# Kernel optimization log

Hardware: AMD Instinct MI355X
Metric: run time of the kernel (lower is better)

Reference implementation:

```python
"""One layer of a hybrid autoregressive decoder trunk with parallel gated token mixers.

Layer (pre-norm, plain residual adds):
  n   = RMSNorm(h)
  one combined projection n @ w_in -> [q_A | k_A | v_A | q_B | k_B | v_B | gate_A | gate_B]
  A: LongNet-style dilated sliding-window attention (8 heads, partial rotary on the
     first quarter of head dims, theta=500000); each head attends under the three
     (window, dilation) patterns (128,1), (512,4), (2048,16) over keys gathered by
     stride, outputs combined by their softmax denominators.
  B: stick-breaking attention (8 heads, no positional encoding, strictly causal),
     swept in 128-query blocks.
  y = (sigmoid(gate_A) * (o_A @ w_up_a) + sigmoid(gate_B) * (o_B @ w_up_b)) @ w_out
  h = h + y
  h = h + MemoryCrossAttention(RMSNorm(h), RMSNorm(mem))   (4 heads, 256 memory tokens)
  h = h + SwiGLU(RMSNorm(h))
Final RMSNorm.

Inputs:  x (BATCH, SEQ, D_MODEL) f32, mem (BATCH, 256, D_MODEL) f32,
         positions (BATCH, SEQ) int32, per-layer weights stacked on a leading DEPTH axis.
Output:  (BATCH, SEQ, D_MODEL).
"""
import jax, jax.numpy as jnp
from jax import lax
import numpy as np

D_MODEL = 1024
BATCH = 16
SEQ = 2048
DEPTH = 1

HEAD_DIM = 64
N_HEADS_DIL = 8
N_HEADS_SB = 8
DIL_WIDTH = N_HEADS_DIL * HEAD_DIM
SB_WIDTH = N_HEADS_SB * HEAD_DIM
DIL_PATTERNS = ((128, 1), (512, 4), (2048, 16))
BLOCK = 128
ROPE_THETA = 500000.0
ROPE_DIM = HEAD_DIM // 4
N_MEM = 256
N_HEADS_MEM = 4
MEM_HEAD_DIM = 128
MEM_WIDTH = N_HEADS_MEM * MEM_HEAD_DIM
D_FF = -(-(8 * D_MODEL) // (3 * 256)) * 256
IN_COLS = 3 * DIL_WIDTH + 3 * SB_WIDTH + 2 * D_MODEL
RMS_EPS = 1e-6
MAX_POS_OFFSET = 1024


def _rmsnorm(x, g):
    xf = x.astype(jnp.float32)
    y = xf * lax.rsqrt(jnp.mean(xf * xf, axis=-1, keepdims=True) + RMS_EPS)
    return (y * g.astype(jnp.float32)).astype(x.dtype)


def _partial_rope(x, positions):
    half = ROPE_DIM // 2
    inv_freq = ROPE_THETA ** (-jnp.arange(half, dtype=jnp.float32) / half)
    ang = positions.astype(jnp.float32)[:, None, :, None] * inv_freq
    cos, sin = jnp.cos(ang), jnp.sin(ang)
    xf = x.astype(jnp.float32)
    x1, x2 = xf[..., :half], xf[..., half:ROPE_DIM]
    out = jnp.concatenate([x1 * cos - x2 * sin, x2 * cos + x1 * sin, xf[..., ROPE_DIM:]], axis=-1)
    return out.astype(x.dtype)


def _dilated_pattern(q, k, v, window, dilation):
    """Causal dilated sliding window: query t reads t - j*dilation, j = 0..window/dilation.
    Keys are gathered by stride: positions t = m*dilation + r form residue streams r,
    inside which this is a banded window of window/dilation previous keys plus self.
    Returns normalised output (B,H,S,hd) f32 and log softmax denominator (B,H,S) f32."""
    B, H, S, hd = q.shape
    L = S // dilation
    n_back = window // dilation
    C = BLOCK
    nb = -(-L // C)
    Lp = nb * C

    def to_stream(t):
        t = t.reshape(B, H, L, dilation, hd).transpose(0, 1, 3, 2, 4)
        t = jnp.pad(t, ((0, 0), (0, 0), (0, 0), (0, Lp - L), (0, 0)))
        return t.reshape(B, H, dilation, nb, C, hd)

    def with_prev(t):
        prev = jnp.pad(t, ((0, 0), (0, 0), (0, 0), (1, 0), (0, 0), (0, 0)))[:, :, :, :-1]
        return jnp.concatenate([prev, t], axis=4)

    qs = to_stream(q)
    kb = with_prev(to_stream(k))
    vb = with_prev(to_stream(v)).astype(jnp.float32)
    s = jnp.einsum('bhrnqd,bhrnkd->bhrnqk', qs, kb,
                   preferred_element_type=jnp.float32) * (hd ** -0.5)
    i = jnp.arange(C)[:, None]
    j = jnp.arange(2 * C)[None, :]
    dist = C + i - j
    band = (dist >= 0) & (dist <= n_back)
    in_cur = j >= C
    blk = jnp.arange(nb)[:, None, None]
    valid = band[None] & ((blk > 0) | in_cur[None])
    s = jnp.where(valid, s, -jnp.inf)
    m = jnp.max(s, axis=-1, keepdims=True)
    p = jnp.exp(s - m)
    den = jnp.sum(p, axis=-1)
    o = jnp.einsum('bhrnqk,bhrnkd->bhrnqd', p, vb) / den[..., None]
    lse = m[..., 0] + jnp.log(den)

    def from_stream(t):
        rest = t.shape[5:]
        t = t.reshape((B, H, dilation, Lp) + rest)[:, :, :, :L]
        t = jnp.moveaxis(t, 2, 3)
        return t.reshape((B, H, S) + rest)

    return from_stream(o), from_stream(lse)


def _dilated_attention(q, k, v):
    outs, lses = [], []
    for window, dilation in DIL_PATTERNS:
        o, lse = _dilated_pattern(q, k, v, window, dilation)
        outs.append(o)
        lses.append(lse)
    alpha = jax.nn.softmax(jnp.stack(lses, axis=0), axis=0)
    return jnp.einsum('gbhs,gbhsd->bhsd', alpha, jnp.stack(outs, axis=0))


def _stick_breaking(q, k, v):
    """A[t,s] = sigmoid(z_ts) * prod_{s<j<t} (1 - sigmoid(z_tj)), s < t; o_t = sum_s A[t,s] v_s."""
    B, H, S, hd = q.shape
    nb = S // BLOCK
    qb = q.reshape(B, H, nb, BLOCK, hd).transpose(2, 0, 1, 3, 4)
    vf = v.astype(jnp.float32)
    kpos = jnp.arange(S)

    def block(args):
        qi, bi = args
        z = jnp.einsum('bhqd,bhkd->bhqk', qi, k,
                       preferred_element_type=jnp.float32) * (hd ** -0.5)
        qpos = bi * BLOCK + jnp.arange(BLOCK)
        strict = kpos[None, :] < qpos[:, None]
        log1m = jnp.where(strict, jax.nn.log_sigmoid(-z), 0.0)
        between = lax.cumsum(log1m, axis=3, reverse=True) - log1m
        a = jnp.where(strict, jnp.exp(jax.nn.log_sigmoid(z) + between), 0.0)
        return jnp.einsum('bhqk,bhkd->bhqd', a, vf)

    o = lax.map(block, (qb, jnp.arange(nb)))
    return o.transpose(1, 2, 0, 3, 4).reshape(B, H, S, hd)


def _memory_attention(hn, mem_n, w_q, w_kv, w_o):
    B, S, _ = hn.shape
    q = (hn @ w_q).reshape(B, S, N_HEADS_MEM, MEM_HEAD_DIM)
    kv = mem_n @ w_kv
    k = kv[..., :MEM_WIDTH].reshape(B, N_MEM, N_HEADS_MEM, MEM_HEAD_DIM)
    v = kv[..., MEM_WIDTH:].reshape(B, N_MEM, N_HEADS_MEM, MEM_HEAD_DIM)
    s = jnp.einsum('bshd,bmhd->bhsm', q, k,
                   preferred_element_type=jnp.float32) * (MEM_HEAD_DIM ** -0.5)
    p = jax.nn.softmax(s, axis=-1)
    o = jnp.einsum('bhsm,bmhd->bshd', p, v.astype(jnp.float32))
    return o.reshape(B, S, MEM_WIDTH).astype(hn.dtype) @ w_o


def _swiglu(n, w_gate, w_up, w_down):
    return (jax.nn.silu(n @ w_gate) * (n @ w_up)) @ w_down


def setup_inputs(seed: int = 0) -> dict:
    key = jax.random.key(seed)
    ks = jax.random.split(key, 20)

    def w(k, shape):
        return jax.random.normal(k, shape, jnp.float32) * (shape[-2] ** -0.5)

    def gain(k, shape):
        return 1.0 + 0.01 * jax.random.normal(k, shape, jnp.float32)

    x = jax.random.normal(ks[0], (BATCH, SEQ, D_MODEL), jnp.float32)
    mem = jax.random.normal(ks[1], (BATCH, N_MEM, D_MODEL), jnp.float32)
    offs = jax.random.randint(ks[2], (BATCH, 1), 0, MAX_POS_OFFSET, dtype=jnp.int32)
    positions = offs + jnp.arange(SEQ, dtype=jnp.int32)[None, :]
    return {
        "x": x,
        "mem": mem,
        "positions": positions,
        "g_mix": gain(ks[3], (DEPTH, D_MODEL)),
        "w_in": w(ks[4], (DEPTH, D_MODEL, IN_COLS)),
        "w_up_a": w(ks[5], (DEPTH, DIL_WIDTH, D_MODEL)),
        "w_up_b": w(ks[6], (DEPTH, SB_WIDTH, D_MODEL)),
        "w_out": w(ks[7], (DEPTH, D_MODEL, D_MODEL)),
        "g_mem_q": gain(ks[8], (DEPTH, D_MODEL)),
        "g_mem_kv": gain(ks[9], (DEPTH, D_MODEL)),
        "w_q_mem": w(ks[10], (DEPTH, D_MODEL, MEM_WIDTH)),
        "w_kv_mem": w(ks[11], (DEPTH, D_MODEL, 2 * MEM_WIDTH)),
        "w_o_mem": w(ks[12], (DEPTH, MEM_WIDTH, D_MODEL)),
        "g_ffn": gain(ks[13], (DEPTH, D_MODEL)),
        "w_ffn_gate": w(ks[14], (DEPTH, D_MODEL, D_FF)),
        "w_ffn_up": w(ks[15], (DEPTH, D_MODEL, D_FF)),
        "w_ffn_down": w(ks[16], (DEPTH, D_FF, D_MODEL)),
        "g_final": gain(ks[17], (D_MODEL,)),
    }


def reference(x, mem, positions, g_mix, w_in, w_up_a, w_up_b, w_out, g_mem_q, g_mem_kv,
              w_q_mem, w_kv_mem, w_o_mem, g_ffn, w_ffn_gate, w_ffn_up, w_ffn_down, g_final):
    B, S, _ = x.shape
    split_at = list(np.cumsum([DIL_WIDTH, DIL_WIDTH, DIL_WIDTH,
                               SB_WIDTH, SB_WIDTH, SB_WIDTH, D_MODEL]))

    def heads(t, nh):
        return t.reshape(B, S, nh, HEAD_DIM).transpose(0, 2, 1, 3)

    def merge(t):
        return t.transpose(0, 2, 1, 3).reshape(B, S, -1).astype(x.dtype)

    h = x
    for l in range(DEPTH):
        n = _rmsnorm(h, g_mix[l])
        proj = n @ w_in[l]
        qa, ka, va, qb, kb, vb, gate_a, gate_b = jnp.split(proj, split_at, axis=-1)
        qa = _partial_rope(heads(qa, N_HEADS_DIL), positions)
        ka = _partial_rope(heads(ka, N_HEADS_DIL), positions)
        o_a = merge(_dilated_attention(qa, ka, heads(va, N_HEADS_DIL)))
        o_b = merge(_stick_breaking(heads(qb, N_HEADS_SB), heads(kb, N_HEADS_SB),
                                    heads(vb, N_HEADS_SB)))
        mixed = (jax.nn.sigmoid(gate_a) * (o_a @ w_up_a[l])
                 + jax.nn.sigmoid(gate_b) * (o_b @ w_up_b[l]))
        h = h + mixed @ w_out[l]
        h = h + _memory_attention(_rmsnorm(h, g_mem_q[l]), _rmsnorm(mem, g_mem_kv[l]),
                                  w_q_mem[l], w_kv_mem[l], w_o_mem[l])
        h = h + _swiglu(_rmsnorm(h, g_ffn[l]), w_ffn_gate[l], w_ffn_up[l], w_ffn_down[l])
    return _rmsnorm(h, g_final)
```

## Files before the change

### kernel.hip

```cpp
#include <hip/hip_runtime.h>
#include <hip/hip_cooperative_groups.h>
#include <cstdio>
namespace cg = cooperative_groups;

#define LAS __attribute__((address_space(3)))
typedef unsigned short bf16_t;
typedef short bf16x8 __attribute__((ext_vector_type(8)));
typedef float f32x4 __attribute__((ext_vector_type(4)));
typedef unsigned u32x4 __attribute__((ext_vector_type(4)));
typedef unsigned u32x2 __attribute__((ext_vector_type(2)));

constexpr int BATCH = 16, SEQ = 2048, DM = 1024, T = BATCH * SEQ;
constexpr int HD = 64, NHA = 8, NHB = 8;
constexpr int INC = 5120;
constexpr int C_QA = 0, C_KA = 512, C_VA = 1024, C_QB = 1536, C_KB = 2048, C_VB = 2560, C_GA = 3072, C_GB = 4096;
constexpr int NMEM = 256, MEMW = 512, DFF = 2816;
constexpr float EPS = 1e-6f;

constexpr size_t MiB = 1ull << 20;
constexpr size_t WS_WIN = 0, WS_WUPA = 10 * MiB, WS_WUPB = 11 * MiB, WS_WOUT = 12 * MiB, WS_WQM = 14 * MiB, WS_WKVM = 15 * MiB,
                 WS_WOM = 17 * MiB, WS_WGU = 18 * MiB, WS_WDN = 29 * MiB, WS_MEMN = 36 * MiB, WS_KVM = 44 * MiB,
                 WS_SS1 = 52 * MiB, WS_SS2 = 54 * MiB, WS_SS3 = 56 * MiB, WS_ROPE = 58 * MiB, WS_BAR = 60 * MiB;
constexpr size_t WS_R1 = 64 * MiB;
constexpr size_t WS_PROJ = 128 * MiB;
constexpr size_t WS_H1 = 128 * MiB, WS_H1B = 256 * MiB, WS_QM = 320 * MiB, WS_OM = 352 * MiB, WS_H2 = 384 * MiB, WS_ACT = 128 * MiB;
constexpr size_t WS_OA = 448 * MiB, WS_OB = 480 * MiB;
constexpr size_t WS_END = 512 * MiB;

struct Params {
    const float* x; const float* mem; const int* pos; const float* g_mix; const float* w_in; const float* w_up_a; const float* w_up_b; const float* w_out;
    const float* g_mem_q; const float* g_mem_kv; const float* w_q_mem; const float* w_kv_mem; const float* w_o_mem; const float* g_ffn;
    const float* w_ffn_gate; const float* w_ffn_up; const float* w_ffn_down; const float* g_final;
    float* out; unsigned char* ws;
};

typedef float f32x2 __attribute__((ext_vector_type(2)));
typedef __bf16 bf16v2 __attribute__((ext_vector_type(2)));
__device__ __forceinline__ unsigned pk_bf16(float lo, float hi) { f32x2 v = {lo, hi}; bf16v2 r = __builtin_convertvector(v, bf16v2); return __builtin_bit_cast(unsigned, r); }
__device__ __forceinline__ bf16_t f2bf(float f) { return (bf16_t)(pk_bf16(f, 0.f) & 0xffffu); }
__device__ __forceinline__ float bf2f(bf16_t b) { return __uint_as_float(((unsigned)b) << 16); }
__device__ __forceinline__ float bflo(unsigned u) { return __uint_as_float(u << 16); }
__device__ __forceinline__ float bfhi(unsigned u) { return __uint_as_float(u & 0xffff0000u); }
__device__ __forceinline__ float wave_sum(float v) {
#pragma unroll
    for (int o = 1; o < 64; o <<= 1) v += __shfl_xor(v, o);
    return v;
}
__device__ __forceinline__ float sigmoidf_(float x) { return 1.f / (1.f + __expf(-x)); }
__device__ __forceinline__ float rstd_of(const float* ss, int row) {
    const f32x4* p = (const f32x4*)(ss + (size_t)row * 16);
    f32x4 a = p[0], b = p[1], c = p[2], d = p[3];
    float s = ((a[0] + a[1]) + (a[2] + a[3])) + ((b[0] + b[1]) + (b[2] + b[3])) + ((c[0] + c[1]) + (c[2] + c[3])) + ((d[0] + d[1]) + (d[2] + d[3]));
    return rsqrtf(s * (1.f / DM) + EPS);
}


#define XB_TMO      128
#define XB_XCNT(j)  (256  + 64 * (j))
#define XB_XSUB(j)  (1280 + 64 * (j))
#define XB_XGEN(j)  (2304 + 64 * (j))
#define XB_TOP      3328
#define XB_TOPGEN   3392
#define XCD_BAR_WORDS 3456
#define XB_SPIN_CAP (1u << 18)
__device__ __forceinline__ unsigned xb_ld(unsigned* p)              { return __hip_atomic_load(p, __ATOMIC_RELAXED, __HIP_MEMORY_SCOPE_AGENT); }
__device__ __forceinline__ unsigned xb_add(unsigned* p, unsigned v) { return __hip_atomic_fetch_add(p, v, __ATOMIC_RELAXED, __HIP_MEMORY_SCOPE_AGENT); }
__device__ __forceinline__ unsigned xb_xcc_id() { return (unsigned)__builtin_amdgcn_s_getreg((3 << 11) | 20) & 0xFu; }
#define XB_SPIN(cond, bar) do { unsigned _sp = 0; while (cond) { __builtin_amdgcn_s_sleep(1); \
    if ((++_sp & 255u) == 0u) { if (xb_ld(&(bar)[XB_TMO])) break; if (_sp > XB_SPIN_CAP) { atomicAdd(&(bar)[XB_TMO], 1u); break; } } } } while (0)
struct XcdBarrier { unsigned* bar; unsigned x; volatile LAS unsigned* st; };
__device__ __forceinline__ XcdBarrier xcd_barrier_post(unsigned* bar, volatile LAS unsigned* st) {
    XcdBarrier b; b.bar = bar; b.x = xb_xcc_id(); b.st = st;
    if (threadIdx.x == 0) (void)xb_add(&bar[XB_XCNT(b.x)], 1u);
    return b;
}
__device__ __forceinline__ void xcd_barrier_complete(unsigned* bar, unsigned x, unsigned& nloc, unsigned& nx) {
    const unsigned G = gridDim.x * gridDim.y * gridDim.z;
    unsigned sum, cnt, mine, sp = 0u;
    for (;;) {
        sum = 0u; cnt = 0u; mine = 0u;
#pragma unroll
        for (unsigned j = 0; j < 16; ++j) { const unsigned c = xb_ld(&bar[XB_XCNT(j)]); sum += c; cnt += (c > 0u) ? 1u : 0u; mine = (j == x) ? c : mine; }
        if (sum == G) break;
        __builtin_amdgcn_s_sleep(1);
        if ((++sp & 255u) == 0u) { if (xb_ld(&bar[XB_TMO])) break; if (sp > XB_SPIN_CAP) { atomicAdd(&bar[XB_TMO], 1u); break; } }
    }
    nloc = mine > 0u ? mine : 1u; nx = cnt > 0u ? cnt : 1u;
}
__device__ __forceinline__ void xcd_barrier(const XcdBarrier& b) {
    asm volatile("s_waitcnt vmcnt(0)" ::: "memory");
    __syncthreads();
    if (threadIdx.x == 0) {
        unsigned* bar = b.bar;
        __builtin_amdgcn_s_waitcnt(0);
        unsigned nloc = b.st[0], nx = b.st[1];
        if (nloc == 0u) { xcd_barrier_complete(bar, b.x, nloc, nx); b.st[0] = nloc; b.st[1] = nx; }
        const unsigned old = xb_add(&bar[XB_XSUB(b.x)], 1u);
        const unsigned gen = old / nloc;
        if (old + 1u == (gen + 1u) * nloc) {
            __builtin_amdgcn_fence(__ATOMIC_RELEASE, "agent");
            asm volatile("s_waitcnt vmcnt(0)" ::: "memory");
            const unsigned og = xb_add(&bar[XB_TOP], 1u);
            const unsigned tg = og / nx;
            if (og + 1u == (tg + 1u) * nx) xb_add(&bar[XB_TOPGEN], 1u);
            else XB_SPIN(xb_ld(&bar[XB_TOPGEN]) == tg, bar);
            __builtin_amdgcn_fence(__ATOMIC_ACQUIRE, "agent");
            xb_add(&bar[XB_XGEN(b.x)], 1u);
            asm volatile("s_waitcnt vmcnt(0)" ::: "memory");
        } else {
            XB_SPIN(xb_ld(&bar[XB_XGEN(b.x)]) == gen, bar);
            __builtin_amdgcn_fence(__ATOMIC_ACQUIRE, "agent");
            asm volatile("s_waitcnt vmcnt(0)" ::: "memory");
        }
    }
    __syncthreads();
}

namespace pg8 {
constexpr int BM = 256, BK = 64, HALF = 128, HTB = HALF * BK * 2, STAGE_BYTES = 8 * HTB, NXCD = 8, WGM = 8;
__host__ __device__ __forceinline__ int lds_byte(int r, int c) { const int st = (r >> 4) * 2 + (c >> 5), rr = r & 15, cc = c & 31, ob = rr * 64 + cc * 2; return st * 1024 + (ob ^ (((ob >> 9) & 1) << 5)); }
__host__ __device__ __forceinline__ void stage_rc(int b, int& R, int& C) { const int st = b / 1024, sb = b % 1024, swz = sb ^ (((sb >> 9) & 1) << 5); R = (st >> 1) * 16 + swz / 64; C = (st & 1) * 32 + (swz % 64) / 2; }
__host__ __device__ __forceinline__ int perm32(int rho) { const int n = rho >> 4, i = rho & 15; return 8 * (i >> 2) + 4 * n + (i & 3); }
struct Unit { int pm, pn; };
struct Gemm { const bf16_t* A; const bf16_t* Bt; int M, N, K; };
struct StaticOrder {
    int nM, nN, nwg, G, c;
    __host__ __device__ void init(int M, int N, int G_, int c_) { nM = M / BM; nN = N / BM; nwg = nM * nN; G = G_; c = c_; }
    __host__ __device__ bool next(int i, Unit& u) const {
        const long L = (long)i * G + c; if (L >= nwg) return false;
        int wgid = (int)L; { const int q = nwg / NXCD, r = nwg % NXCD, xcd = wgid % NXCD, off = wgid / NXCD; wgid = (xcd < r ? xcd * (q + 1) : r * (q + 1) + (xcd - r) * q) + off; }
        const int nig = WGM * nN, gid = wgid / nig, fm = gid * WGM, gsz = (nM - fm) < WGM ? (nM - fm) : WGM;
        u.pm = fm + ((wgid % nig) % gsz); u.pn = (wgid % nig) / gsz; return true;
    }
};

template <class Epi>
__device__ __forceinline__ void gemm_phase(LAS unsigned char* lds, const Gemm g, const StaticOrder& S, const Epi& E) {
    int tid = threadIdx.x; asm volatile("" : "+v"(tid));
    const int wid = __builtin_amdgcn_readfirstlane(tid >> 6), lane = tid & 63, wr = wid >> 2, wc = wid & 3, fr = lane & 15, fq = lane >> 4;
    const int K = g.K, nt = K / BK;
    unsigned voffA[2], voffB[2];
#pragma unroll
    for (int i = 0; i < 2; ++i) { int R, C; stage_rc(tid * 16 + i * 8192, R, C); const int Rb = Epi::PERM ? ((R & ~31) + perm32(R & 31)) : R;
        voffA[i] = (unsigned)(R * K + C) * 2u; voffB[i] = (unsigned)(Rb * K + C) * 2u; }
    const size_t kstep = (size_t)(BK * 2);
    const size_t hstep = (size_t)HALF * K * 2;
    const size_t tstep = 2 * hstep;
    const unsigned ldsw = (unsigned)wid * 1024u;
    const int aoff = lds_byte(wr * 64 + fr, fq * 8), boff = lds_byte(wc * 32 + fr, fq * 8);
#define PG8_SA(b, h) (((b) * 2 + (h)) * HTB)
#define PG8_SB(b, h) ((4 + (b) * 2 + (h)) * HTB)
#define PG8_STAGE(bufoff, gbase, voff) do { _Pragma("unroll") for (int _i = 0; _i < 2; ++_i) \
        __builtin_amdgcn_global_load_lds((const unsigned*)((const char*)(gbase) + (voff)[_i]), (LAS unsigned*)(lds + (bufoff) + ldsw + _i * 8192), 16, 0, 0); } while (0)
#define PG8_LDA(dst, b, h) do { _Pragma("unroll") for (int m = 0; m < 4; ++m) _Pragma("unroll") for (int k = 0; k < 2; ++k) dst[m][k] = *(const LAS bf16x8*)(lds + PG8_SA(b, h) + aoff + m * 2048 + k * 1024); } while (0)
#define PG8_LDB(dst, b, h) do { _Pragma("unroll") for (int n = 0; n < 2; ++n) _Pragma("unroll") for (int k = 0; k < 2; ++k) dst[n][k] = *(const LAS bf16x8*)(lds + PG8_SB(b, h) + boff + n * 2048 + k * 1024); } while (0)
#define PG8_MMA(ai, bj, At, Bt) do { __builtin_amdgcn_s_setprio(1); _Pragma("unroll") for (int m = 0; m < 4; ++m) _Pragma("unroll") for (int n = 0; n < 2; ++n) _Pragma("unroll") for (int k = 0; k < 2; ++k) \
        acc[ai][bj][m][n] = __builtin_amdgcn_mfma_f32_16x16x32_bf16(Bt[n][k], At[m][k], acc[ai][bj][m][n], 0, 0, 0); __builtin_amdgcn_s_setprio(0); } while (0)
#define PG8_WAIT_V(n) asm volatile("s_waitcnt vmcnt(" #n ")" ::: "memory")
#define PG8_WAIT_L(n) asm volatile("s_waitcnt lgkmcnt(" #n ")" ::: "memory")
#define PG8_BAR __builtin_amdgcn_s_barrier()
#define PG8_SCHED __builtin_amdgcn_sched_barrier(0)
    Unit cur, nxt; int ui = 0;
    if (!S.next(0, cur)) return;
    f32x4 acc[2][2][4][2];
#pragma unroll
    for (int a = 0; a < 2; ++a)
#pragma unroll
        for (int b = 0; b < 2; ++b)
#pragma unroll
            for (int m = 0; m < 4; ++m)
#pragma unroll
                for (int n = 0; n < 2; ++n) acc[a][b][m][n] = (f32x4){0.f, 0.f, 0.f, 0.f};
    bf16x8 At[4][2], B0[2][2], B1[2][2];
    const char* cA = (const char*)g.A + (size_t)cur.pm * tstep; const char* cB = (const char*)g.Bt + (size_t)cur.pn * tstep;
    PG8_STAGE(PG8_SB(0, 0), cB, voffB); PG8_STAGE(PG8_SA(0, 0), cA, voffA); PG8_STAGE(PG8_SB(0, 1), cB + hstep, voffB); PG8_STAGE(PG8_SA(0, 1), cA + hstep, voffA);
    if (wr == 1) PG8_BAR;
    PG8_WAIT_V(4); PG8_BAR;
    PG8_STAGE(PG8_SB(1, 0), cB + kstep, voffB); PG8_STAGE(PG8_SA(1, 0), cA + kstep, voffA); PG8_STAGE(PG8_SB(1, 1), cB + hstep + kstep, voffB);
    PG8_WAIT_V(6); PG8_BAR;
    for (;;) {
        const bool has_next = S.next(ui + 1, nxt);
        const char* nA = has_next ? (const char*)g.A + (size_t)nxt.pm * tstep : cA; const char* nB = has_next ? (const char*)g.Bt + (size_t)nxt.pn * tstep : cB;
        for (int t = 0; t < nt; t += 2) {
            const bool last = (t == nt - 2);
            const char* a1 = cA + (size_t)(t + 1) * kstep;
            const char* a2 = last ? nA : cA + (size_t)(t + 2) * kstep; const char* b2 = last ? nB : cB + (size_t)(t + 2) * kstep;
            const char* a3 = a2 + kstep; const char* b3 = b2 + kstep;
            if constexpr (Epi::HAS_MID) { if (t == nt / 2) E.mid(acc, cur, wr, wc, fr, fq); }
            PG8_LDB(B0, 0, 0); PG8_SCHED; PG8_LDA(At, 0, 0); PG8_STAGE(PG8_SA(1, 1), a1 + hstep, voffA);
            PG8_WAIT_L(8); PG8_BAR; PG8_WAIT_L(0); PG8_MMA(0, 0, At, B0); PG8_BAR; PG8_SCHED;
            PG8_LDB(B1, 0, 1); PG8_STAGE(PG8_SB(0, 0), b2, voffB);
            PG8_BAR; PG8_WAIT_L(0); PG8_MMA(0, 1, At, B1); PG8_BAR;
            PG8_LDA(At, 0, 1); PG8_STAGE(PG8_SA(0, 0), a2, voffA);
            PG8_BAR; PG8_WAIT_L(0); PG8_MMA(1, 0, At, B0); PG8_BAR; PG8_SCHED;
            PG8_STAGE(PG8_SB(0, 1), b2 + hstep, voffB);
            PG8_WAIT_V(6); PG8_BAR; PG8_MMA(1, 1, At, B1); PG8_BAR;
            PG8_LDB(B0, 1, 0); PG8_SCHED; PG8_LDA(At, 1, 0); PG8_STAGE(PG8_SA(0, 1), a2 + hstep, voffA);
            PG8_WAIT_L(8); PG8_BAR; PG8_WAIT_L(0); PG8_MMA(0, 0, At, B0); PG8_BAR; PG8_SCHED;
            PG8_LDB(B1, 1, 1); PG8_STAGE(PG8_SB(1, 0), b3, voffB);
            PG8_BAR; PG8_WAIT_L(0); PG8_MMA(0, 1, At, B1); PG8_BAR;
            PG8_LDA(At, 1, 1); PG8_STAGE(PG8_SA(1, 0), a3, voffA);
            PG8_BAR; PG8_WAIT_L(0); PG8_MMA(1, 0, At, B0); PG8_BAR; PG8_SCHED;
            PG8_STAGE(PG8_SB(1, 1), b3 + hstep, voffB);
            PG8_WAIT_V(6); PG8_BAR; PG8_MMA(1, 1, At, B1); PG8_BAR;
        }
        E(acc, cur, wr, wc, fr, fq);
        if (!has_next) break;
#pragma unroll
        for (int a = 0; a < 2; ++a)
#pragma unroll
            for (int b = 0; b < 2; ++b)
#pragma unroll
                for (int m = 0; m < 4; ++m)
#pragma unroll
                    for (int n = 0; n < 2; ++n) acc[a][b][m][n] = (f32x4){0.f, 0.f, 0.f, 0.f};
        cur = nxt; cA = nA; cB = nB; ++ui;
    }
    PG8_WAIT_V(0);
    if (wr == 0) PG8_BAR;
    PG8_BAR;
#undef PG8_SA
#undef PG8_SB
#undef PG8_STAGE
#undef PG8_LDA
#undef PG8_LDB
#undef PG8_MMA
#undef PG8_WAIT_V
#undef PG8_WAIT_L
#undef PG8_BAR
#undef PG8_SCHED
}
}
using pg8::Unit; using pg8::Gemm;

struct EpiBf16 {
    static constexpr bool PERM = true, HAS_MID = false;
    bf16_t* O; int ldc; const float* ss; int sig_from; const float* rope; int rope_below; int qkv_tiles; bf16_t* gates;
    __device__ __forceinline__ void operator()(const f32x4 (&acc)[2][2][4][2], const Unit& u, int wr, int wc, int fr, int fq) const {
        const int row0 = u.pm * 256 + wr * 64 + fr, col0 = u.pn * 256 + wc * 32 + 8 * fq;
        const bool sig = u.pn >= sig_from;
#pragma unroll
        for (int ai = 0; ai < 2; ++ai)
#pragma unroll
            for (int m = 0; m < 4; ++m) {
                const int row = row0 + ai * 128 + m * 16;
                const float rs = ss ? rstd_of(ss, row) : 1.f;
#pragma unroll
                for (int bj = 0; bj < 2; ++bj) {
                    f32x4 v0 = acc[ai][bj][m][0] * rs, v1 = acc[ai][bj][m][1] * rs;
                    if (sig) {
#pragma unroll
                        for (int j = 0; j < 4; ++j) { v0[j] = sigmoidf_(v0[j]); v1[j] = sigmoidf_(v1[j]); }
                    }
                    if (u.pn < rope_below && (wc & 1) == 0) {
                        f32x4 p0, p1;
#pragma unroll
                        for (int j = 0; j < 4; ++j) { p0[j] = __shfl_xor(v0[j], 16); p1[j] = __shfl_xor(v1[j], 16); }
                        if (fq < 2) {
                            const f32x4 c0 = *(const f32x4*)(rope + (size_t)row * 16), c1 = *(const f32x4*)(rope + (size_t)row * 16 + 4);
                            f32x4 s0 = *(const f32x4*)(rope + (size_t)row * 16 + 8), s1 = *(const f32x4*)(rope + (size_t)row * 16 + 12);
                            if (fq == 0) { s0 = -s0; s1 = -s1; }
                            v0 = v0 * c0 + p0 * s0; v1 = v1 * c1 + p1 * s1;
                        }
                    }
                    u32x4 o; o[0] = pk_bf16(v0[0], v0[1]); o[1] = pk_bf16(v0[2], v0[3]); o[2] = pk_bf16(v1[0], v1[1]); o[3] = pk_bf16(v1[2], v1[3]);
                    if (qkv_tiles > 0) {
                        const int col = col0 + bj * 128;
                        if (u.pn < qkv_tiles) *(u32x4*)(O + (size_t)(col >> 9) * ((size_t)T * 512) + ((size_t)((row >> 11) * 8 + ((col >> 6) & 7)) * SEQ + (row & (SEQ - 1))) * 64 + (col & 63)) = o;
                        else *(u32x4*)(gates + (size_t)row * 2048 + (col - 256 * qkv_tiles)) = o;
                    } else *(u32x4*)(O + (size_t)row * ldc + col0 + bj * 128) = o;
                }
            }
    }
};
struct EpiGate {
    static constexpr bool PERM = true, HAS_MID = true;
    const bf16_t* gates; bf16_t* O;
    __device__ __forceinline__ void mid(f32x4 (&acc)[2][2][4][2], const Unit& u, int wr, int wc, int fr, int fq) const {
        int row0 = u.pm * 256 + wr * 64 + fr, col0 = u.pn * 256 + wc * 32 + 8 * fq;
        asm volatile("" : "+v"(row0), "+v"(col0));
#pragma unroll
        for (int ai = 0; ai < 2; ++ai)
#pragma unroll
            for (int m = 0; m < 4; ++m) {
                const int row = row0 + ai * 128 + m * 16;
#pragma unroll
                for (int bj = 0; bj < 2; ++bj) {
                    const int col = col0 + bj * 128;
                    const u32x4 ga = *(const u32x4*)(gates + (size_t)row * 2048 + col), gb = *(const u32x4*)(gates + (size_t)row * 2048 + 1024 + col);
#pragma unroll
                    for (int q = 0; q < 4; ++q) {
                        const float a0 = bflo(ga[q]), a1 = bfhi(ga[q]), b0 = fmaxf(bflo(gb[q]), -60.f), b1 = fmaxf(bfhi(gb[q]), -60.f);
                        const float r0 = (1.f + __expf(-b0)) * __builtin_amdgcn_rcpf(1.f + __expf(-a0)), r1 = (1.f + __expf(-b1)) * __builtin_amdgcn_rcpf(1.f + __expf(-a1));
                        acc[ai][bj][m][q >> 1][(q & 1) * 2] *= r0; acc[ai][bj][m][q >> 1][(q & 1) * 2 + 1] *= r1;
                    }
                }
                __builtin_amdgcn_sched_barrier(0);
            }
    }
    __device__ __forceinline__ void operator()(const f32x4 (&acc)[2][2][4][2], const Unit& u, int wr, int wc, int fr, int fq) const {
        const int row0 = u.pm * 256 + wr * 64 + fr, col0 = u.pn * 256 + wc * 32 + 8 * fq;
#pragma unroll
        for (int ai = 0; ai < 2; ++ai)
#pragma unroll
            for (int m = 0; m < 4; ++m) {
                const int row = row0 + ai * 128 + m * 16;
#pragma unroll
                for (int bj = 0; bj < 2; ++bj) {
                    const int col = col0 + bj * 128;
                    const u32x4 gb = *(const u32x4*)(gates + (size_t)row * 2048 + 1024 + col);
                    float r[8];
#pragma unroll
                    for (int q = 0; q < 4; ++q) {
                        const float b0 = fmaxf(bflo(gb[q]), -60.f), b1 = fmaxf(bfhi(gb[q]), -60.f);
                        r[2 * q] = acc[ai][bj][m][q >> 1][(q & 1) * 2] * __builtin_amdgcn_rcpf(1.f + __expf(-b0));
                        r[2 * q + 1] = acc[ai][bj][m][q >> 1][(q & 1) * 2 + 1] * __builtin_amdgcn_rcpf(1.f + __expf(-b1));
                    }
                    u32x4 o; o[0] = pk_bf16(r[0], r[1]); o[1] = pk_bf16(r[2], r[3]); o[2] = pk_bf16(r[4], r[5]); o[3] = pk_bf16(r[6], r[7]);
                    *(u32x4*)(O + (size_t)row * DM + col) = o;
                }
            }
    }
};
struct EpiRes {
    static constexpr bool PERM = false, HAS_MID = false;
    const float* R; const bf16_t* Rb; float* H; bf16_t* Hb; float* SS;
    __device__ __forceinline__ void operator()(const f32x4 (&acc)[2][2][4][2], const Unit& u, int wr, int wc, int fr, int fq) const {
        const int row0 = u.pm * 256 + wr * 64 + fr, col0 = u.pn * 256 + wc * 32 + 4 * fq;
#pragma unroll
        for (int ai = 0; ai < 2; ++ai)
#pragma unroll
            for (int m = 0; m < 4; ++m) {
                const int row = row0 + ai * 128 + m * 16;
                float s = 0.f;
#pragma unroll
                for (int bj = 0; bj < 2; ++bj)
#pragma unroll
                    for (int n = 0; n < 2; ++n) {
                        const int col = col0 + bj * 128 + n * 16;
                        f32x4 rr;
                        if (R) rr = *(const f32x4*)(R + (size_t)row * DM + col);
                        else { const u32x2 rb = *(const u32x2*)(Rb + (size_t)row * DM + col); rr[0] = bflo(rb[0]); rr[1] = bfhi(rb[0]); rr[2] = bflo(rb[1]); rr[3] = bfhi(rb[1]); }
                        const f32x4 h = rr + acc[ai][bj][m][n];
                        if (H) *(f32x4*)(H + (size_t)row * DM + col) = h;
                        if (Hb) { u32x2 o; o[0] = pk_bf16(h[0], h[1]); o[1] = pk_bf16(h[2], h[3]); *(u32x2*)(Hb + (size_t)row * DM + col) = o; }
                        s += (h[0] * h[0] + h[1] * h[1]) + (h[2] * h[2] + h[3] * h[3]);
                    }
                s += __shfl_xor(s, 16); s += __shfl_xor(s, 32);
                if (fq == 0) SS[(size_t)row * 16 + u.pn * 4 + wc] = s;
            }
    }
};
struct EpiSwiGLU {
    static constexpr bool PERM = true, HAS_MID = false;
    bf16_t* O; const float* ss;
    __device__ __forceinline__ void operator()(const f32x4 (&acc)[2][2][4][2], const Unit& u, int wr, int wc, int fr, int fq) const {
        const int row0 = u.pm * 256 + wr * 64 + fr, col0 = u.pn * 128 + wc * 32 + 8 * fq;
#pragma unroll
        for (int ai = 0; ai < 2; ++ai)
#pragma unroll
            for (int m = 0; m < 4; ++m) {
                const int row = row0 + ai * 128 + m * 16;
                const float rs = rstd_of(ss, row);
                float r[8];
#pragma unroll
                for (int n = 0; n < 2; ++n)
#pragma unroll
                    for (int j = 0; j < 4; ++j) { const float gg = acc[ai][0][m][n][j] * rs, uu = acc[ai][1][m][n][j] * rs; r[n * 4 + j] = gg * sigmoidf_(gg) * uu; }
                u32x4 o; o[0] = pk_bf16(r[0], r[1]); o[1] = pk_bf16(r[2], r[3]); o[2] = pk_bf16(r[4], r[5]); o[3] = pk_bf16(r[6], r[7]);
                *(u32x4*)(O + (size_t)row * DFF + col0) = o;
            }
    }
};

struct Ctx { int tid, lane, wave, gw, ngw, gt, ngt; };

__device__ __forceinline__ void p_transpose(const Ctx& c, LAS unsigned char* lds, const float* W, bf16_t* Wt, int K, int N, const float* g, int mode, int& cursor, int ldw = 0, int koff = 0) {
    if (ldw == 0) ldw = K;
    LAS float* scr = (LAS float*)(lds + c.wave * 8704);
    const int nblk = N / 32, nitems = (K / 64) * nblk, lane = c.lane;
    int first = (c.gw - cursor % c.ngw + c.ngw) % c.ngw;
    for (int it = first; it < nitems; it += c.ngw) {
        const int kb = it / nblk, nb = it % nblk, k0 = 64 * kb, n0 = 32 * nb;
#pragma unroll 8
        for (int i = 0; i < 32; ++i) { const int kk = 2 * i + (lane >> 5); float v = W[(size_t)(k0 + kk) * N + n0 + (lane & 31)]; if (g) v *= g[k0 + kk]; scr[kk * 33 + (lane & 31)] = v; }
        asm volatile("s_waitcnt lgkmcnt(0)" ::: "memory");
        const int ch = lane & 7;
#pragma unroll
        for (int j = 0; j < 4; ++j) { const int n = (lane >> 3) + 8 * j; const LAS float* sp = scr + (8 * ch) * 33 + n;
            u32x4 o; o[0] = pk_bf16(sp[0], sp[33]); o[1] = pk_bf16(sp[2 * 33], sp[3 * 33]); o[2] = pk_bf16(sp[4 * 33], sp[5 * 33]); o[3] = pk_bf16(sp[6 * 33], sp[7 * 33]);
            const int nn = n0 + n, row = mode == 0 ? nn : (256 * (nn >> 7) + (nn & 127) + (mode == 2 ? 128 : 0));
            *(u32x4*)(Wt + (size_t)row * ldw + koff + k0 + 8 * ch) = o; }
        asm volatile("s_waitcnt lgkmcnt(0)" ::: "memory");
    }
    cursor += nitems;
}
__device__ __forceinline__ void p_rmsnorm_rows(const Ctx& c, const float* x, const float* g, bf16_t* out, int rows) {
    f32x4 gg[4];
#pragma unroll
    for (int j = 0; j < 4; ++j) gg[j] = ((const f32x4*)g)[c.lane + 64 * j];
    for (int r0 = c.gw; r0 < rows; r0 += 2 * c.ngw) {
        const int r1 = r0 + c.ngw; const bool has1 = r1 < rows; const int r1c = has1 ? r1 : r0;
        const f32x4* xa = (const f32x4*)(x + (size_t)r0 * DM) + c.lane; const f32x4* xb = (const f32x4*)(x + (size_t)r1c * DM) + c.lane;
        f32x4 va[4], vb[4]; float sa = 0.f, sb = 0.f;
#pragma unroll
        for (int j = 0; j < 4; ++j) { va[j] = xa[64 * j]; vb[j] = xb[64 * j]; }
#pragma unroll
        for (int j = 0; j < 4; ++j) { sa += (va[j][0] * va[j][0] + va[j][1] * va[j][1]) + (va[j][2] * va[j][2] + va[j][3] * va[j][3]); sb += (vb[j][0] * vb[j][0] + vb[j][1] * vb[j][1]) + (vb[j][2] * vb[j][2] + vb[j][3] * vb[j][3]); }
        const float ra = rsqrtf(wave_sum(sa) * (1.f / DM) + EPS), rb = rsqrtf(wave_sum(sb) * (1.f / DM) + EPS);
#pragma unroll
        for (int j = 0; j < 4; ++j) {
            u32x2 o; o[0] = pk_bf16(va[j][0] * ra * gg[j][0], va[j][1] * ra * gg[j][1]); o[1] = pk_bf16(va[j][2] * ra * gg[j][2], va[j][3] * ra * gg[j][3]);
            ((u32x2*)(out + (size_t)r0 * DM))[c.lane + 64 * j] = o;
            if (has1) { u32x2 q; q[0] = pk_bf16(vb[j][0] * rb * gg[j][0], vb[j][1] * rb * gg[j][1]); q[1] = pk_bf16(vb[j][2] * rb * gg[j][2], vb[j][3] * rb * gg[j][3]);
                ((u32x2*)(out + (size_t)r1 * DM))[c.lane + 64 * j] = q; }
        }
    }
}
__device__ __forceinline__ void p_rope_table(const Ctx& c, const int* pos, float* tab) {
    for (int i = c.gt; i < T * 8; i += c.ngt) {
        const int tok = i >> 3, f = i & 7;
        const double inv = f == 0 ? 1.0 : f == 1 ? 0.19392274474868576 : f == 2 ? 0.03760603093086393 : f == 3 ? 0.007292664737217109 : f == 4 ? 0.001414213562373095 :
                           f == 5 ? 0.0002742481756762073 : f == 6 ? 5.318295896944988e-05 : 1.031338537721246e-05;
        const double rev = (double)pos[tok] * inv * 0.15915494309189535;
        const float fr = (float)(rev - rint(rev));
        tab[(size_t)tok * 16 + f] = __builtin_amdgcn_cosf(fr);
        tab[(size_t)tok * 16 + 8 + f] = __builtin_amdgcn_sinf(fr);
    }
}
__device__ __forceinline__ void p_final(const Ctx& c, float* out, const float* ss, const float* g) {
    f32x4 gg[4];
#pragma unroll
    for (int j = 0; j < 4; ++j) gg[j] = ((const f32x4*)g)[c.lane + 64 * j];
    for (int r0 = c.gw; r0 < T; r0 += 2 * c.ngw) {
        const int r1 = r0 + c.ngw; const bool has1 = r1 < T; const int r1c = has1 ? r1 : r0;
        f32x4* xa = (f32x4*)(out + (size_t)r0 * DM) + c.lane; f32x4* xb = (f32x4*)(out + (size_t)r1c * DM) + c.lane;
        f32x4 va[4], vb[4];
#pragma unroll
        for (int j = 0; j < 4; ++j) { va[j] = xa[64 * j]; vb[j] = xb[64 * j]; }
        const float ra = rstd_of(ss, r0), rb = rstd_of(ss, r1c);
#pragma unroll
        for (int j = 0; j < 4; ++j) { xa[64 * j] = va[j] * ra * gg[j]; if (has1) xb[64 * j] = vb[j] * rb * gg[j]; }
    }
}

typedef float f32x16 __attribute__((ext_vector_type(16)));
typedef short s16x4 __attribute__((ext_vector_type(4)));
#define MFMA32(a, b, c) __builtin_amdgcn_mfma_f32_32x32x16_bf16((a), (b), (c), 0, 0, 0)
constexpr int ATT_FLAG_OFF = 40960;
#ifndef ATT_DUP_A
#define ATT_DUP_A 0
#endif
#ifndef ATT_DUP_B
#define ATT_DUP_B 0
#endif
template <int MODE, int HDIM, int KT>
__device__ __forceinline__ void attn_item(LAS unsigned char* lds, const bf16_t* Qp, int ldq, const bf16_t* Kp, const bf16_t* Vp, int ldkv, bf16_t* Op, int ldo, int q0, int nkeys) {
    constexpr int KS = HDIM / 16, DD = HDIM / 32, KROW = HDIM * 2 + 16, VROW = KT * 2 + 8, NCH = HDIM / 8, PER = KT * NCH / 512, NSUB = KT / 32;
    static_assert(KT * KROW + HDIM * VROW + 128 <= ATT_FLAG_OFF, "attention LDS tiles overlap the flag words");
    int tid = threadIdx.x; asm volatile("" : "+v"(tid));
    const int lane = tid & 63, w = __builtin_amdgcn_readfirstlane(tid >> 6), r = lane & 31, hh = lane >> 5;
    const int tq0 = q0 + 32 * w, tq = tq0 + r;
    LAS unsigned char* Ks = lds; LAS unsigned char* Vt = lds + KT * KROW;
    LAS unsigned* flags = (LAS unsigned*)(lds + ATT_FLAG_OFF);
    bf16x8 Qf[KS];
#pragma unroll
    for (int ks = 0; ks < KS; ++ks) Qf[ks] = *(const bf16x8*)(Qp + (size_t)tq * ldq + 16 * ks + 8 * hh);
    f32x16 Oacc[DD];
#pragma unroll
    for (int dd = 0; dd < DD; ++dd)
#pragma unroll
        for (int i = 0; i < 16; ++i) Oacc[dd][i] = 0.f;
    float m = -INFINITY, l = 0.f, run = (MODE == 1) ? 1.f : 0.f; unsigned done_w = 0u;
    float w8[8], u4[4], fgc[4], fmn[16], fbias = 0.f;
    if (MODE == 0) {
        const int cc = r & 15, e = cc & 3, f = cc >> 3; const bool act = (hh == ((cc >> 2) & 1)); const int c4 = r & 3;
#pragma unroll
        for (int i = 0; i < 8; ++i) { w8[i] = (act && (i & 3) == e && (i >> 2) == f) ? 1.f : 0.f; asm volatile("" : "+v"(w8[i])); }
        fbias = act ? 0.f : -INFINITY; asm volatile("" : "+v"(fbias));
#pragma unroll
        for (int j = 0; j < 4; ++j) { u4[j] = (j == c4) ? 1.f : 0.f; asm volatile("" : "+v"(u4[j])); }
#pragma unroll
        for (int g = 0; g < 4; ++g) { fgc[g] = (((r - 4 * hh - c4 - 8 * g) & 15) == 0) ? 2.f : 1.f; asm volatile("" : "+v"(fgc[g])); }
#pragma unroll
        for (int i = 0; i < 16; ++i) { const int dm = (r - 4 * hh - ((i & 3) + 8 * (i >> 2))) & 15; fmn[i] = 1.f + ((dm & 3) == 0 ? 1.f : 0.f) + (dm == 0 ? 1.f : 0.f); asm volatile("" : "+v"(fmn[i])); }
    }
    const int kt_hi = (MODE == 2) ? (nkeys / KT - 1) : ((q0 + 255) / KT);
    u32x4 kA[PER], vA[PER], kB[PER], vB[PER];
#define ATT_GLOAD(KR, VR, kt) do { _Pragma("unroll") for (int p_ = 0; p_ < PER; ++p_) { const int idx_ = tid + 512 * p_, key_ = idx_ / NCH, ch_ = idx_ % NCH; \
        KR[p_] = *(const u32x4*)(Kp + (size_t)(KT * (kt) + key_) * ldkv + ch_ * 8); VR[p_] = *(const u32x4*)(Vp + (size_t)(KT * (kt) + key_) * ldkv + ch_ * 8); } } while (0)
    auto stage = [&](const u32x4 (&KR)[PER], const u32x4 (&VR)[PER]) -> bool {
        if (MODE == 1 && lane == 0) flags[w] = done_w;
        __syncthreads();
#pragma unroll
        for (int p_ = 0; p_ < PER; ++p_) { const int idx_ = tid + 512 * p_, key_ = idx_ / NCH, ch_ = idx_ % NCH;
            *(LAS u32x4*)(Ks + key_ * KROW + ch_ * 16) = KR[p_];
#pragma unroll
            for (int j = 0; j < 8; ++j) *(LAS bf16_t*)(Vt + (ch_ * 8 + j) * VROW + ch_ * 8 + key_ * 2) = (bf16_t)((VR[p_][j >> 1] >> (16 * (j & 1))) & 0xffffu);
        }
        bool alldone = false;
        if (MODE == 1) { unsigned a = 1u;
#pragma unroll
            for (int i = 0; i < 8; ++i) a &= flags[i];
            alldone = a != 0u; }
        __syncthreads();
        return alldone;
    };
// ... 296 lines not shown
```

Measured before the change: 1.686 ms.

## Permute GEMM B columns and DPP-exchange epilogue rows for full-line stores

A new LINE mode remaps the B-operand row permutation so each wave owns 64 contiguous output columns instead of two 32-column strips 128 apart. In the epilogue, lanes swap halves with a DPP row exchange, so each lane writes 16-byte chunks that together cover whole contiguous 128-byte lines across rows r and r+8. This applies to the projection, gate and residual epilogues, and the residual GEMM switches from unpermuted to permuted B. The aim is to cut partial cache-line writes and scattered stores, at the price of extra DPP moves and more complex index math.

```diff
diff --git a/kernel.hip b/kernel.hip
--- a/kernel.hip
+++ b/kernel.hip
@@ -141,11 +141,12 @@
     const int K = g.K, nt = K / BK;
     unsigned voffA[2], voffB[2];
 #pragma unroll
-    for (int i = 0; i < 2; ++i) { int R, C; stage_rc(tid * 16 + i * 8192, R, C); const int Rb = Epi::PERM ? ((R & ~31) + perm32(R & 31)) : R;
+    for (int i = 0; i < 2; ++i) { int R, C; stage_rc(tid * 16 + i * 8192, R, C); const int Rb = Epi::LINE ? ((R >> 5) * 64 + perm32(R & 31)) : (Epi::PERM ? ((R & ~31) + perm32(R & 31)) : R);
         voffA[i] = (unsigned)(R * K + C) * 2u; voffB[i] = (unsigned)(Rb * K + C) * 2u; }
     const size_t kstep = (size_t)(BK * 2);
     const size_t hstep = (size_t)HALF * K * 2;
     const size_t tstep = 2 * hstep;
+    const size_t hstepB = Epi::LINE ? (size_t)32 * K * 2 : hstep;
     const unsigned ldsw = (unsigned)wid * 1024u;
     const int aoff = lds_byte(wr * 64 + fr, fq * 8), boff = lds_byte(wc * 32 + fr, fq * 8);
 #define PG8_SA(b, h) (((b) * 2 + (h)) * HTB)
@@ -173,10 +174,10 @@
                 for (int n = 0; n < 2; ++n) acc[a][b][m][n] = (f32x4){0.f, 0.f, 0.f, 0.f};
     bf16x8 At[4][2], B0[2][2], B1[2][2];
     const char* cA = (const char*)g.A + (size_t)cur.pm * tstep; const char* cB = (const char*)g.Bt + (size_t)cur.pn * tstep;
-    PG8_STAGE(PG8_SB(0, 0), cB, voffB); PG8_STAGE(PG8_SA(0, 0), cA, voffA); PG8_STAGE(PG8_SB(0, 1), cB + hstep, voffB); PG8_STAGE(PG8_SA(0, 1), cA + hstep, voffA);
+    PG8_STAGE(PG8_SB(0, 0), cB, voffB); PG8_STAGE(PG8_SA(0, 0), cA, voffA); PG8_STAGE(PG8_SB(0, 1), cB + hstepB, voffB); PG8_STAGE(PG8_SA(0, 1), cA + hstep, voffA);
     if (wr == 1) PG8_BAR;
     PG8_WAIT_V(4); PG8_BAR;
-    PG8_STAGE(PG8_SB(1, 0), cB + kstep, voffB); PG8_STAGE(PG8_SA(1, 0), cA + kstep, voffA); PG8_STAGE(PG8_SB(1, 1), cB + hstep + kstep, voffB);
+    PG8_STAGE(PG8_SB(1, 0), cB + kstep, voffB); PG8_STAGE(PG8_SA(1, 0), cA + kstep, voffA); PG8_STAGE(PG8_SB(1, 1), cB + hstepB + kstep, voffB);
     PG8_WAIT_V(6); PG8_BAR;
     for (;;) {
         const bool has_next = S.next(ui + 1, nxt);
@@ -193,7 +194,7 @@
             PG8_BAR; PG8_WAIT_L(0); PG8_MMA(0, 1, At, B1); PG8_BAR;
             PG8_LDA(At, 0, 1); PG8_STAGE(PG8_SA(0, 0), a2, voffA);
             PG8_BAR; PG8_WAIT_L(0); PG8_MMA(1, 0, At, B0); PG8_BAR; PG8_SCHED;
-            PG8_STAGE(PG8_SB(0, 1), b2 + hstep, voffB);
+            PG8_STAGE(PG8_SB(0, 1), b2 + hstepB, voffB);
             PG8_WAIT_V(6); PG8_BAR; PG8_MMA(1, 1, At, B1); PG8_BAR;
             PG8_LDB(B0, 1, 0); PG8_SCHED; PG8_LDA(At, 1, 0); PG8_STAGE(PG8_SA(0, 1), a2 + hstep, voffA);
             PG8_WAIT_L(8); PG8_BAR; PG8_WAIT_L(0); PG8_MMA(0, 0, At, B0); PG8_BAR; PG8_SCHED;
@@ -201,7 +202,7 @@
             PG8_BAR; PG8_WAIT_L(0); PG8_MMA(0, 1, At, B1); PG8_BAR;
             PG8_LDA(At, 1, 1); PG8_STAGE(PG8_SA(1, 0), a3, voffA);
             PG8_BAR; PG8_WAIT_L(0); PG8_MMA(1, 0, At, B0); PG8_BAR; PG8_SCHED;
-            PG8_STAGE(PG8_SB(1, 1), b3 + hstep, voffB);
+            PG8_STAGE(PG8_SB(1, 1), b3 + hstepB, voffB);
             PG8_WAIT_V(6); PG8_BAR; PG8_MMA(1, 1, At, B1); PG8_BAR;
         }
         E(acc, cur, wr, wc, fr, fq);
@@ -233,18 +234,34 @@
 }
 using pg8::Unit; using pg8::Gemm;
 
+__device__ __forceinline__ void line_pair(u32x4& a, u32x4& b, bool lo) {
+#pragma unroll
+    for (int q = 0; q < 4; ++q) {
+        const unsigned send = lo ? b[q] : a[q];
+        const unsigned recv = (unsigned)__builtin_amdgcn_update_dpp(0, (int)send, 0x128  , 0xf, 0xf, false);
+        if (lo) b[q] = recv; else a[q] = recv;
+    }
+}
 struct EpiBf16 {
-    static constexpr bool PERM = true, HAS_MID = false;
+    static constexpr bool PERM = true, HAS_MID = false, LINE = true;
     bf16_t* O; int ldc; const float* ss; int sig_from; const float* rope; int rope_below; int qkv_tiles; bf16_t* gates;
+    __device__ __forceinline__ bf16_t* addr(int row, int col, int pn) const {
+        if (qkv_tiles > 0) {
+            if (pn < qkv_tiles) return O + (size_t)(col >> 9) * ((size_t)T * 512) + ((size_t)((row >> 11) * 8 + ((col >> 6) & 7)) * SEQ + (row & (SEQ - 1))) * 64 + (col & 63);
+            return gates + (size_t)row * 2048 + (col - 256 * qkv_tiles);
+        }
+        return O + (size_t)row * ldc + col;
+    }
     __device__ __forceinline__ void operator()(const f32x4 (&acc)[2][2][4][2], const Unit& u, int wr, int wc, int fr, int fq) const {
-        const int row0 = u.pm * 256 + wr * 64 + fr, col0 = u.pn * 256 + wc * 32 + 8 * fq;
-        const bool sig = u.pn >= sig_from;
+        const int row0 = u.pm * 256 + wr * 64 + fr, col0 = u.pn * 256 + wc * 64 + 8 * fq;
+        const bool sig = u.pn >= sig_from, lo = fr < 8;
 #pragma unroll
         for (int ai = 0; ai < 2; ++ai)
 #pragma unroll
             for (int m = 0; m < 4; ++m) {
                 const int row = row0 + ai * 128 + m * 16;
                 const float rs = ss ? rstd_of(ss, row) : 1.f;
+                u32x4 o[2];
 #pragma unroll
                 for (int bj = 0; bj < 2; ++bj) {
                     f32x4 v0 = acc[ai][bj][m][0] * rs, v1 = acc[ai][bj][m][1] * rs;
@@ -252,7 +269,7 @@
 #pragma unroll
                         for (int j = 0; j < 4; ++j) { v0[j] = sigmoidf_(v0[j]); v1[j] = sigmoidf_(v1[j]); }
                     }
-                    if (u.pn < rope_below && (wc & 1) == 0) {
+                    if (bj == 0 && u.pn < rope_below) {
                         f32x4 p0, p1;
 #pragma unroll
                         for (int j = 0; j < 4; ++j) { p0[j] = __shfl_xor(v0[j], 16); p1[j] = __shfl_xor(v1[j], 16); }
@@ -263,21 +280,20 @@
                             v0 = v0 * c0 + p0 * s0; v1 = v1 * c1 + p1 * s1;
                         }
                     }
-                    u32x4 o; o[0] = pk_bf16(v0[0], v0[1]); o[1] = pk_bf16(v0[2], v0[3]); o[2] = pk_bf16(v1[0], v1[1]); o[3] = pk_bf16(v1[2], v1[3]);
-                    if (qkv_tiles > 0) {
-                        const int col = col0 + bj * 128;
-                        if (u.pn < qkv_tiles) *(u32x4*)(O + (size_t)(col >> 9) * ((size_t)T * 512) + ((size_t)((row >> 11) * 8 + ((col >> 6) & 7)) * SEQ + (row & (SEQ - 1))) * 64 + (col & 63)) = o;
-                        else *(u32x4*)(gates + (size_t)row * 2048 + (col - 256 * qkv_tiles)) = o;
-                    } else *(u32x4*)(O + (size_t)row * ldc + col0 + bj * 128) = o;
+                    o[bj][0] = pk_bf16(v0[0], v0[1]); o[bj][1] = pk_bf16(v0[2], v0[3]); o[bj][2] = pk_bf16(v1[0], v1[1]); o[bj][3] = pk_bf16(v1[2], v1[3]);
                 }
+                line_pair(o[0], o[1], lo);
+                const int colx = col0 + (lo ? 0 : 32);
+                *(u32x4*)addr(lo ? row : row - 8, colx, u.pn) = o[0];
+                *(u32x4*)addr(lo ? row + 8 : row, colx, u.pn) = o[1];
             }
     }
 };
 struct EpiGate {
-    static constexpr bool PERM = true, HAS_MID = true;
+    static constexpr bool PERM = true, HAS_MID = true, LINE = true;
     const bf16_t* gates; bf16_t* O;
     __device__ __forceinline__ void mid(f32x4 (&acc)[2][2][4][2], const Unit& u, int wr, int wc, int fr, int fq) const {
-        int row0 = u.pm * 256 + wr * 64 + fr, col0 = u.pn * 256 + wc * 32 + 8 * fq;
+        int row0 = u.pm * 256 + wr * 64 + fr, col0 = u.pn * 256 + wc * 64 + 8 * fq;
         asm volatile("" : "+v"(row0), "+v"(col0));
 #pragma unroll
         for (int ai = 0; ai < 2; ++ai)
@@ -286,7 +302,7 @@
                 const int row = row0 + ai * 128 + m * 16;
 #pragma unroll
                 for (int bj = 0; bj < 2; ++bj) {
-                    const int col = col0 + bj * 128;
+                    const int col = col0 + bj * 32;
                     const u32x4 ga = *(const u32x4*)(gates + (size_t)row * 2048 + col), gb = *(const u32x4*)(gates + (size_t)row * 2048 + 1024 + col);
 #pragma unroll
                     for (int q = 0; q < 4; ++q) {
@@ -299,15 +315,16 @@
             }
     }
     __device__ __forceinline__ void operator()(const f32x4 (&acc)[2][2][4][2], const Unit& u, int wr, int wc, int fr, int fq) const {
-        const int row0 = u.pm * 256 + wr * 64 + fr, col0 = u.pn * 256 + wc * 32 + 8 * fq;
+        const int row0 = u.pm * 256 + wr * 64 + fr, col0 = u.pn * 256 + wc * 64 + 8 * fq; const bool lo = fr < 8;
 #pragma unroll
         for (int ai = 0; ai < 2; ++ai)
 #pragma unroll
             for (int m = 0; m < 4; ++m) {
                 const int row = row0 + ai * 128 + m * 16;
+                u32x4 oo[2];
 #pragma unroll
                 for (int bj = 0; bj < 2; ++bj) {
-                    const int col = col0 + bj * 128;
+                    const int col = col0 + bj * 32;
                     const u32x4 gb = *(const u32x4*)(gates + (size_t)row * 2048 + 1024 + col);
                     float r[8];
 #pragma unroll
@@ -316,43 +333,47 @@
                         r[2 * q] = acc[ai][bj][m][q >> 1][(q & 1) * 2] * __builtin_amdgcn_rcpf(1.f + __expf(-b0));
                         r[2 * q + 1] = acc[ai][bj][m][q >> 1][(q & 1) * 2 + 1] * __builtin_amdgcn_rcpf(1.f + __expf(-b1));
                     }
-                    u32x4 o; o[0] = pk_bf16(r[0], r[1]); o[1] = pk_bf16(r[2], r[3]); o[2] = pk_bf16(r[4], r[5]); o[3] = pk_bf16(r[6], r[7]);
-                    *(u32x4*)(O + (size_t)row * DM + col) = o;
+                    oo[bj][0] = pk_bf16(r[0], r[1]); oo[bj][1] = pk_bf16(r[2], r[3]); oo[bj][2] = pk_bf16(r[4], r[5]); oo[bj][3] = pk_bf16(r[6], r[7]);
                 }
+                line_pair(oo[0], oo[1], lo);
+                const int colx = col0 + (lo ? 0 : 32);
+                *(u32x4*)(O + (size_t)(lo ? row : row - 8) * DM + colx) = oo[0];
+                *(u32x4*)(O + (size_t)(lo ? row + 8 : row) * DM + colx) = oo[1];
             }
     }
 };
 struct EpiRes {
-    static constexpr bool PERM = false, HAS_MID = false;
+    static constexpr bool PERM = true, HAS_MID = false, LINE = true;
     const float* R; const bf16_t* Rb; float* H; bf16_t* Hb; float* SS;
     __device__ __forceinline__ void operator()(const f32x4 (&acc)[2][2][4][2], const Unit& u, int wr, int wc, int fr, int fq) const {
-        const int row0 = u.pm * 256 + wr * 64 + fr, col0 = u.pn * 256 + wc * 32 + 4 * fq;
+        const int row0 = u.pm * 256 + wr * 64 + fr, col0 = u.pn * 256 + wc * 64 + 8 * fq; const bool lo = fr < 8;
 #pragma unroll
         for (int ai = 0; ai < 2; ++ai)
 #pragma unroll
             for (int m = 0; m < 4; ++m) {
                 const int row = row0 + ai * 128 + m * 16;
-                float s = 0.f;
-#pragma unroll
-                for (int bj = 0; bj < 2; ++bj)
-#pragma unroll
-                    for (int n = 0; n < 2; ++n) {
-                        const int col = col0 + bj * 128 + n * 16;
-                        f32x4 rr;
-                        if (R) rr = *(const f32x4*)(R + (size_t)row * DM + col);
-                        else { const u32x2 rb = *(const u32x2*)(Rb + (size_t)row * DM + col); rr[0] = bflo(rb[0]); rr[1] = bfhi(rb[0]); rr[2] = bflo(rb[1]); rr[3] = bfhi(rb[1]); }
-                        const f32x4 h = rr + acc[ai][bj][m][n];
-                        if (H) *(f32x4*)(H + (size_t)row * DM + col) = h;
-                        if (Hb) { u32x2 o; o[0] = pk_bf16(h[0], h[1]); o[1] = pk_bf16(h[2], h[3]); *(u32x2*)(Hb + (size_t)row * DM + col) = o; }
-                        s += (h[0] * h[0] + h[1] * h[1]) + (h[2] * h[2] + h[3] * h[3]);
-                    }
+                float s = 0.f; u32x4 ob[2];
+#pragma unroll
+                for (int bj = 0; bj < 2; ++bj) {
+                    const int col = col0 + bj * 32;
+                    f32x4 r0, r1;
+                    if (R) { r0 = *(const f32x4*)(R + (size_t)row * DM + col); r1 = *(const f32x4*)(R + (size_t)row * DM + col + 4); }
+                    else { const u32x4 rb = *(const u32x4*)(Rb + (size_t)row * DM + col);
+                        r0[0] = bflo(rb[0]); r0[1] = bfhi(rb[0]); r0[2] = bflo(rb[1]); r0[3] = bfhi(rb[1]); r1[0] = bflo(rb[2]); r1[1] = bfhi(rb[2]); r1[2] = bflo(rb[3]); r1[3] = bfhi(rb[3]); }
+                    const f32x4 h0 = r0 + acc[ai][bj][m][0], h1 = r1 + acc[ai][bj][m][1];
+                    if (H) { *(f32x4*)(H + (size_t)row * DM + col) = h0; *(f32x4*)(H + (size_t)row * DM + col + 4) = h1; }
+                    ob[bj][0] = pk_bf16(h0[0], h0[1]); ob[bj][1] = pk_bf16(h0[2], h0[3]); ob[bj][2] = pk_bf16(h1[0], h1[1]); ob[bj][3] = pk_bf16(h1[2], h1[3]);
+                    s += ((h0[0] * h0[0] + h0[1] * h0[1]) + (h0[2] * h0[2] + h0[3] * h0[3])) + ((h1[0] * h1[0] + h1[1] * h1[1]) + (h1[2] * h1[2] + h1[3] * h1[3]));
+                }
+                if (Hb) { line_pair(ob[0], ob[1], lo); const int colx = col0 + (lo ? 0 : 32);
+                    *(u32x4*)(Hb + (size_t)(lo ? row : row - 8) * DM + colx) = ob[0]; *(u32x4*)(Hb + (size_t)(lo ? row + 8 : row) * DM + colx) = ob[1]; }
                 s += __shfl_xor(s, 16); s += __shfl_xor(s, 32);
                 if (fq == 0) SS[(size_t)row * 16 + u.pn * 4 + wc] = s;
             }
     }
 };
 struct EpiSwiGLU {
-    static constexpr bool PERM = true, HAS_MID = false;
+    static constexpr bool PERM = true, HAS_MID = false, LINE = false;
     bf16_t* O; const float* ss;
     __device__ __forceinline__ void operator()(const f32x4 (&acc)[2][2][4][2], const Unit& u, int wr, int wc, int fr, int fq) const {
         const int row0 = u.pm * 256 + wr * 64 + fr, col0 = u.pn * 128 + wc * 32 + 8 * fq;
```

New measurement: 1.633 ms. 1.03x faster.
